# Optimization experiments

Hardware: AMD Instinct MI355X
Metric: run time of the kernel (lower is better)

## Reference

```python
import math
import jax, jax.numpy as jnp
from jax import lax

D_MODEL = 1024
BATCH = 1
SEQ = 16384
DEPTH = 2

GRID_W = 64
CTX_LEN = 256
HEAD_DIM = 64
ROPE_THETA = 10000.0
ROPE_FREQS = HEAD_DIM // 4
Q_BLOCK = 128
RMS_EPS = 1e-6

CONV_W = D_MODEL // 2
GQA_HEADS = 8
KV_HEADS = 2
GQA_W = GQA_HEADS * HEAD_DIM
KV_W = KV_HEADS * HEAD_DIM
EV_IN = 3 * CONV_W + GQA_W + 2 * KV_W
EV_SPLITS = [CONV_W, 2 * CONV_W, 3 * CONV_W, 3 * CONV_W + GQA_W, 3 * CONV_W + GQA_W + KV_W]
EV_KV_OFF = 3 * CONV_W + GQA_W
EV_OUT = CONV_W + GQA_W

S5_W = D_MODEL // 2
S5_GROUP_CH = 16
S5_GROUPS = S5_W // S5_GROUP_CH
S5_STATE = 64
S5_DT_MIN = 1e-3
S5_DT_MAX = 1e-1
DIFF_HEADS = 4
DIFF_W = DIFF_HEADS * 2 * HEAD_DIM
OD_IN = S5_W + 3 * DIFF_W
OD_SPLITS = [S5_W, S5_W + DIFF_W, S5_W + 2 * DIFF_W]
OD_K_OFF = S5_W + DIFF_W
OD_OUT = S5_W + DIFF_W

D_FF = 2816

N_EVEN = (DEPTH + 1) // 2
N_ODD = DEPTH // 2
F32 = jnp.float32


def rmsnorm(x, g, eps=RMS_EPS):
    xf = x.astype(F32)
    y = xf * lax.rsqrt(jnp.mean(xf * xf, axis=-1, keepdims=True) + eps)
    return (y * g.astype(F32)).astype(x.dtype)


def modulate(x, g, shift, scale):
    return rmsnorm(x, g) * (1 + scale) + shift


def dwconv3(x, w):
    xp = jnp.pad(x, ((0, 0), (1, 1), (0, 0)))
    return xp[:, :-2] * w[0] + xp[:, 1:-1] * w[1] + xp[:, 2:] * w[2]


def rope_tables(rows):
    row = jnp.repeat(jnp.arange(rows, dtype=F32), GRID_W)
    col = jnp.tile(jnp.arange(GRID_W, dtype=F32), rows)
    inv = ROPE_THETA ** (-jnp.arange(ROPE_FREQS, dtype=F32) / ROPE_FREQS)
    ang = jnp.concatenate([row[:, None] * inv, col[:, None] * inv], axis=-1)
    return jnp.cos(ang), jnp.sin(ang)


def apply_rope(x, cos, sin):
    half = x.shape[-1] // 2
    bshape = (1, x.shape[1]) + (1,) * (x.ndim - 3) + (half,)
    cs = cos.reshape(bshape)
    sn = sin.reshape(bshape)
    xf = x.astype(F32).reshape(x.shape[:-1] + (half, 2))
    xe, xo = xf[..., 0], xf[..., 1]
    out = jnp.stack([xe * cs - xo * sn, xe * sn + xo * cs], axis=-1)
    return out.reshape(x.shape).astype(x.dtype)


def _blocks(x):
    b, l = x.shape[:2]
    return jnp.moveaxis(x.reshape((b, l // Q_BLOCK, Q_BLOCK) + x.shape[2:]), 1, 0)


def _unblocks(y):
    nb, b, qb = y.shape[:3]
    return jnp.moveaxis(y, 0, 1).reshape((b, nb * qb) + y.shape[3:])


def gqa_attention(q, k, v):
    b, l, h, d = q.shape
    kvh = k.shape[2]
    qg = q.reshape(b, l, kvh, h // kvh, d)
    scale = d ** -0.5

    def one_block(qb):
        s = jnp.einsum('bqkgd,bskd->bkgqs', qb, k).astype(F32) * scale
        p = jax.nn.softmax(s, axis=-1).astype(v.dtype)
        return jnp.einsum('bkgqs,bskd->bqkgd', p, v)

    o = _unblocks(lax.map(one_block, _blocks(qg)))
    return o.reshape(b, l, h * d)


def diff_attention(q, k, v, lam):
    scale = q.shape[-1] ** -0.5

    def one_block(qb):
        s = jnp.einsum('bqhcd,bshcd->bhcqs', qb, k).astype(F32) * scale
        p = jax.nn.softmax(s, axis=-1)
        a = (p[:, :, 0] - lam * p[:, :, 1]).astype(v.dtype)
        return jnp.einsum('bhqs,bshe->bqhe', a, v)

    return _unblocks(lax.map(one_block, _blocks(q)))


def s5_discretise(a_re, a_im, log_dt, b_re, b_im):
    dt = jnp.exp(log_dt)[:, None]
    mag = jnp.exp(a_re * dt)
    ab_re = mag * jnp.cos(a_im * dt)
    ab_im = mag * jnp.sin(a_im * dt)
    nr, ni = ab_re - 1.0, ab_im
    den = a_re * a_re + a_im * a_im
    cr = ((nr * a_re + ni * a_im) / den)[..., None]
    ci = ((ni * a_re - nr * a_im) / den)[..., None]
    bb_re = cr * b_re - ci * b_im
    bb_im = cr * b_im + ci * b_re
    return ab_re, ab_im, bb_re, bb_im


def _complex_affine_combine(e1, e2):
    a1r, a1i, b1r, b1i = e1
    a2r, a2i, b2r, b2i = e2
    return (a2r * a1r - a2i * a1i,
            a2r * a1i + a2i * a1r,
            a2r * b1r - a2i * b1i + b2r,
            a2r * b1i + a2i * b1r + b2i)


def s5_scan(bu_re, bu_im, ab_re, ab_im, h0, reverse):
    if h0 is not None:
        h0r, h0i = h0
        edge = -1 if reverse else 0
        bu_re = bu_re.at[:, edge].add(ab_re * h0r - ab_im * h0i)
        bu_im = bu_im.at[:, edge].add(ab_re * h0i + ab_im * h0r)
    a_re = jnp.broadcast_to(ab_re, bu_re.shape)
    a_im = jnp.broadcast_to(ab_im, bu_im.shape)
    _, _, hr, hi = lax.associative_scan(_complex_affine_combine, (a_re, a_im, bu_re, bu_im),
                                        reverse=reverse, axis=1)
    return hr, hi


def s5_input(ug, bb_re, bb_im):
    return (jnp.einsum('blgh,gph->blgp', ug, bb_re), jnp.einsum('blgh,gph->blgp', ug, bb_im))


def s5_readout(hr, hi, c_re, c_im):
    b, l, g, _ = hr.shape
    y = jnp.einsum('gcp,blgp->blgc', c_re, hr) - jnp.einsum('gcp,blgp->blgc', c_im, hi)
    return y.reshape(b, l, g * c_re.shape[1])


def s5_glu(y, u, d_skip, glu_w):
    z = jax.nn.gelu(y + d_skip.astype(F32) * u.astype(F32)).astype(u.dtype)
    val, gate = jnp.split(z @ glu_w, 2, axis=-1)
    return val * jax.nn.sigmoid(gate)


def s5_bidirectional(u, uc, a_re, a_im, log_dt, b_re, b_im, c_re, c_im, d_skip, glu_w, ctx_out):
    b, l, _ = u.shape
    ug = u.astype(F32).reshape(b, l, S5_GROUPS, S5_GROUP_CH)
    ucg = uc.astype(F32).reshape(b, uc.shape[1], S5_GROUPS, S5_GROUP_CH)
    ys, ycs = [], []
    for direction in range(2):
        rev = direction == 1
        ab_re, ab_im, bb_re, bb_im = s5_discretise(
            a_re[direction].astype(F32), a_im[direction].astype(F32), log_dt[direction].astype(F32),
            b_re[direction].astype(F32), b_im[direction].astype(F32))
        cr, ci = c_re[direction].astype(F32), c_im[direction].astype(F32)
        hcr, hci = s5_scan(*s5_input(ucg, bb_re, bb_im), ab_re, ab_im, None, rev)
        edge = 0 if rev else -1
        hr, hi = s5_scan(*s5_input(ug, bb_re, bb_im), ab_re, ab_im, (hcr[:, edge], hci[:, edge]), rev)
        ys.append(s5_readout(hr, hi, cr, ci))
        if ctx_out:
            ycs.append(s5_readout(hcr, hci, cr, ci))
    y = s5_glu(ys[0] + ys[1], u, d_skip, glu_w)
    yc = s5_glu(ycs[0] + ycs[1], uc, d_skip, glu_w) if ctx_out else None
    return y, yc


def conv_ffn(h, w_up, conv_w, conv_b, w_down):
    u = dwconv3(h @ w_up, conv_w) + conv_b
    a, g = jnp.split(u, 2, axis=-1)
    return (a * jax.nn.silu(g)) @ w_down


def mixer_conv_gqa(h, hc, w_in, conv_w, q_g, k_g, w_out, cos, sin, ctx_out):
    b, l, _ = h.shape
    cl = hc.shape[1]
    gb, gc, hv, q, k, v = jnp.split(h @ w_in, EV_SPLITS, axis=-1)
    y_conv = gb * dwconv3(gc * hv, conv_w)
    q = apply_rope(rmsnorm(q.reshape(b, l, GQA_HEADS, HEAD_DIM), q_g), cos, sin)
    k = apply_rope(rmsnorm(k.reshape(b, l, KV_HEADS, HEAD_DIM), k_g), cos, sin)
    v = v.reshape(b, l, KV_HEADS, HEAD_DIM)
    if ctx_out:
        cgb, cgc, chv, cq, ck, cv = jnp.split(hc @ w_in, EV_SPLITS, axis=-1)
    else:
        ck, cv = jnp.split(hc @ w_in[:, EV_KV_OFF:], [KV_W], axis=-1)
    kc = rmsnorm(ck.reshape(b, cl, KV_HEADS, HEAD_DIM), k_g)
    vc = cv.reshape(b, cl, KV_HEADS, HEAD_DIM)
    y_att = gqa_attention(q, jnp.concatenate([kc, k], axis=1), jnp.concatenate([vc, v], axis=1))
    y = jnp.concatenate([y_conv, y_att], axis=-1) @ w_out
    if not ctx_out:
        return y, None
    yc_conv = cgb * dwconv3(cgc * chv, conv_w)
    qc = rmsnorm(cq.reshape(b, cl, GQA_HEADS, HEAD_DIM), q_g)
    yc_att = gqa_attention(qc, kc, vc)
    yc = jnp.concatenate([yc_conv, yc_att], axis=-1) @ w_out
    return y, yc


def mixer_s5_diff(h, hc, w_in, a_re, a_im, log_dt, b_re, b_im, c_re, c_im, d_skip, glu_w,
                  lam_q1, lam_k1, lam_q2, lam_k2, subln_g, w_out, cos, sin, lam_init, ctx_out):
    b, l, _ = h.shape
    cl = hc.shape[1]
    u, q, k, v = jnp.split(h @ w_in, OD_SPLITS, axis=-1)
    if ctx_out:
        uc, qc, kc, vc = jnp.split(hc @ w_in, OD_SPLITS, axis=-1)
    else:
        uc = hc @ w_in[:, :S5_W]
        kc, vc = jnp.split(hc @ w_in[:, OD_K_OFF:], 2, axis=-1)
    y_s5, yc_s5 = s5_bidirectional(u, uc, a_re, a_im, log_dt, b_re, b_im, c_re, c_im, d_skip, glu_w, ctx_out)

    lam = (jnp.exp(jnp.sum(lam_q1.astype(F32) * lam_k1.astype(F32)))
           - jnp.exp(jnp.sum(lam_q2.astype(F32) * lam_k2.astype(F32))) + lam_init)
    q = apply_rope(q.reshape(b, l, DIFF_HEADS, 2, HEAD_DIM), cos, sin)
    k = apply_rope(k.reshape(b, l, DIFF_HEADS, 2, HEAD_DIM), cos, sin)
    v = v.reshape(b, l, DIFF_HEADS, 2 * HEAD_DIM)
    kc = kc.reshape(b, cl, DIFF_HEADS, 2, HEAD_DIM)
    vc = vc.reshape(b, cl, DIFF_HEADS, 2 * HEAD_DIM)
    o = diff_attention(q, jnp.concatenate([kc, k], axis=1), jnp.concatenate([vc, v], axis=1), lam)
    y_att = (rmsnorm(o, subln_g) * (1.0 - lam_init)).reshape(b, l, DIFF_W)
    y = jnp.concatenate([y_s5, y_att], axis=-1) @ w_out
    if not ctx_out:
        return y, None
    oc = diff_attention(qc.reshape(b, cl, DIFF_HEADS, 2, HEAD_DIM), kc, vc, lam)
    yc_att = (rmsnorm(oc, subln_g) * (1.0 - lam_init)).reshape(b, cl, DIFF_W)
    yc = jnp.concatenate([yc_s5, yc_att], axis=-1) @ w_out
    return y, yc


def setup_inputs(seed: int = 0) -> dict:
    key = jax.random.key(seed)
    ks = iter(jax.random.split(key, 40))

    def nrm(shape, std):
        return std * jax.random.normal(next(ks), shape, F32)

    def gain(shape):
        return 1.0 + nrm(shape, 0.02)

    d, ne, no = D_MODEL, N_EVEN, N_ODD
    p = {}
    p['x'] = nrm((BATCH, SEQ, d), 1.0)
    p['c'] = nrm((BATCH, d), 1.0)
    p['ctx'] = nrm((BATCH, CTX_LEN, d), 1.0)
# ... rest of the reference not shown
```

## Files before the change

### kernel.hip

```cpp
#include <hip/hip_runtime.h>
#include <hip/hip_cooperative_groups.h>
#include <stdint.h>
#include <stdio.h>
namespace cg = cooperative_groups;

#define DI __device__ __forceinline__
typedef unsigned short u16;
typedef short bf16x8 __attribute__((ext_vector_type(8)));
typedef float f32x16 __attribute__((ext_vector_type(16)));
typedef float f32x4 __attribute__((ext_vector_type(4)));
typedef __bf16 bf2_t __attribute__((ext_vector_type(2)));
typedef float f2_t __attribute__((ext_vector_type(2)));

constexpr int DM = 1024;
constexpr int LSEQ = 16384;
constexpr int CTXN = 256;
constexpr int MT = LSEQ + CTXN;
constexpr int DFF = 2816;
constexpr int NCHUNK = MT / 64;
constexpr int LDS_BYTES = 77824;
#ifndef REP_A
#define REP_A 1
#endif
#ifndef REP_G
// ... 157 lines not shown
        xv[j].w += gg.w * (yv[j].w * rinv * g.w);
        *(float4*)(xo + j * 256 + lane * 4) = xv[j];
      }
    }
    if (HAS_H) {
      float ss = 0.f;
#pragma unroll
      for (int j = 0; j < 4; ++j) ss += xv[j].x * xv[j].x + xv[j].y * xv[j].y + xv[j].z * xv[j].z + xv[j].w * xv[j].w;
      ss = wsum(ss);
      const float rinv = rsqrtf(ss * (1.f / DM) + 1e-6f);
      const float* sh = modh + (size_t)(isc ? 6 : 0) * DM + shift_idx * DM;
      const float* sc = sh + DM;
#pragma unroll
      for (int j = 0; j < 4; ++j) {
        float4 g = *(const float4*)(gpre + j * 256 + lane * 4);
        float4 s1 = *(const float4*)(sh + j * 256 + lane * 4);
        float4 s2 = *(const float4*)(sc + j * 256 + lane * 4);
        float h0 = xv[j].x * rinv * g.x * (1.f + s2.x) + s1.x;
        float h1 = xv[j].y * rinv * g.y * (1.f + s2.y) + s1.y;
        float h2 = xv[j].z * rinv * g.z * (1.f + s2.z) + s1.z;
        float h3 = xv[j].w * rinv * g.w * (1.f + s2.w) + s1.w;
        uint2 o; o.x = pk2(h0, h1); o.y = pk2(h2, h3);
        *(uint2*)(Hout + (size_t)row * DM + j * 256 + lane * 4) = o;
      }
    }
  }
}

enum { EPI_SPLIT = 0, EPI_F32 = 1, EPI_GLU = 2, EPI_FFNUP = 3 };
struct GemmDesc {
  const u16* A; const u16* Bt; int lda; int K; int nN; int tm0; int nM;
  void* d0; void* d1; int ld0; int ld1; int split;
  const float* cw; const float* cb;
};

template <int MODE>
DI void gemm_tile(const GemmDesc& g, char* smem, int tmi, int tn) {
  const int tid = threadIdx.x, lane = tid & 63, w = tid >> 6, h = lane >> 5, l31 = lane & 31;
  const int wm = w >> 1, wn = w & 1;
  constexpr int ASZ = 256 * 80, BSZ = 128 * 80, STG = ASZ + BSZ;
  const u16* arow[4];
  int seq_base = 0, seq_len = MT, vrow0 = tmi * 256;
  if (MODE == EPI_FFNUP) {
    if (tmi < 2) { seq_base = 0; seq_len = CTXN; vrow0 = 254 * tmi - 1; }
    else { seq_base = CTXN; seq_len = LSEQ; vrow0 = 254 * (tmi - 2) - 1; }
  }
#pragma unroll
  for (int j = 0; j < 4; ++j) {
    int r = (tid + 256 * j) >> 2;
    int kc = (tid + 256 * j) & 3;
    if (MODE == EPI_FFNUP) {
      int v = vrow0 + r;
      arow[j] = (v >= 0 && v < seq_len) ? g.A + (size_t)(seq_base + v) * g.lda + kc * 8 : nullptr;
    } else {
      arow[j] = g.A + (size_t)(vrow0 + r) * g.lda + kc * 8;
    }
  }
  const u16* brow[2];
#pragma unroll
  for (int j = 0; j < 2; ++j) {
    int n = (tid + 256 * j) >> 2, kc = (tid + 256 * j) & 3;
    brow[j] = g.Bt + (size_t)(tn * 128 + n) * g.K + kc * 8;
  }
  f32x16 acc[4][2];
#pragma unroll
  for (int a = 0; a < 4; ++a)
#pragma unroll
    for (int b = 0; b < 2; ++b)
#pragma unroll
      for (int i = 0; i < 16; ++i) acc[a][b][i] = 0.f;

  uint4 ra[4], rb[2];
  const int nk = g.K >> 5;
  auto gload = [&](int kt) {
#pragma unroll
    for (int j = 0; j < 4; ++j) {
      if (MODE == EPI_FFNUP) {
        if (arow[j]) ra[j] = *(const uint4*)(arow[j] + kt * 32); else ra[j] = make_uint4(0, 0, 0, 0);
      } else ra[j] = *(const uint4*)(arow[j] + kt * 32);
    }
#pragma unroll
    for (int j = 0; j < 2; ++j) rb[j] = *(const uint4*)(brow[j] + kt * 32);
  };
  auto swrite = [&](int buf) {
    char* sa = smem + buf * STG;
#pragma unroll
    for (int j = 0; j < 4; ++j) { int c = tid + 256 * j; *(uint4*)(sa + (c >> 2) * 80 + (c & 3) * 16) = ra[j]; }
#pragma unroll
    for (int j = 0; j < 2; ++j) { int c = tid + 256 * j; *(uint4*)(sa + ASZ + (c >> 2) * 80 + (c & 3) * 16) = rb[j]; }
  };
  gload(0); swrite(0); __syncthreads();
  for (int kt = 0; kt < nk; ++kt) {
    if (kt + 1 < nk) gload(kt + 1);
    const char* sa = smem + (kt & 1) * STG + (wm * 128 + l31) * 80 + h * 16;
    const char* sb = smem + (kt & 1) * STG + ASZ + (wn * 64 + l31) * 80 + h * 16;
#pragma unroll
    for (int ks = 0; ks < 2; ++ks) {
      bf16x8 af[4], bf[2];
#pragma unroll
      for (int mi = 0; mi < 4; ++mi) af[mi] = *(const bf16x8*)(sa + mi * 32 * 80 + ks * 32);
#pragma unroll
      for (int ni = 0; ni < 2; ++ni) bf[ni] = *(const bf16x8*)(sb + ni * 32 * 80 + ks * 32);
#pragma unroll
      for (int mi = 0; mi < 4; ++mi)
#pragma unroll
        for (int ni = 0; ni < 2; ++ni) acc[mi][ni] = MFMA32(af[mi], bf[ni], acc[mi][ni]);
    }
    if (kt + 1 < nk) swrite((kt + 1) & 1);
    __syncthreads();
  }
  const int rbase = tmi * 256 + wm * 128;
  const int cbase = tn * 128 + wn * 64;
  if (MODE == EPI_SPLIT) {
#pragma unroll
    for (int mi = 0; mi < 4; ++mi)
#pragma unroll
      for (int ni = 0; ni < 2; ++ni) {
        const int col = cbase + ni * 32 + l31;
        u16* dst; int ld, cc;
        if (col < g.split) { dst = (u16*)g.d0; ld = g.ld0; cc = col; } else { dst = (u16*)g.d1; ld = g.ld1; cc = col - g.split; }
#pragma unroll
        for (int i = 0; i < 16; ++i) {
          const int row = rbase + mi * 32 + crow(i, h);
          dst[(size_t)row * ld + cc] = f2bf(acc[mi][ni][i]);
        }
      }
  } else if (MODE == EPI_F32) {
    float* dst = (float*)g.d0;
#pragma unroll
    for (int mi = 0; mi < 4; ++mi)
#pragma unroll
      for (int ni = 0; ni < 2; ++ni) {
        const int col = cbase + ni * 32 + l31;
#pragma unroll
        for (int i = 0; i < 16; ++i) {
          const int row = rbase + mi * 32 + crow(i, h);
          dst[(size_t)row * g.ld0 + col] = acc[mi][ni][i];
        }
      }
  } else if (MODE == EPI_GLU) {
    u16* dst = (u16*)g.d0;
    const int col = (tn * 2 + wn) * 32 + l31;
#pragma unroll
    for (int mi = 0; mi < 4; ++mi)
#pragma unroll
      for (int i = 0; i < 16; ++i) {
        const int row = rbase + mi * 32 + crow(i, h);
        float v = acc[mi][0][i] * sigmoid_f(acc[mi][1][i]);
        dst[(size_t)row * g.ld0 + col] = f2bf(v);
      }
  } else {
    constexpr int TS = 536;
#pragma unroll
    for (int mi = 0; mi < 4; ++mi)
#pragma unroll
      for (int ni = 0; ni < 2; ++ni) {
        const int c = wn * 64 + ni * 32 + l31;
#pragma unroll
        for (int q = 0; q < 4; ++q) {
          const int r = wm * 128 + mi * 32 + 8 * q + 4 * h;
          uint2 v; v.x = pk2(acc[mi][ni][4 * q], acc[mi][ni][4 * q + 1]); v.y = pk2(acc[mi][ni][4 * q + 2], acc[mi][ni][4 * q + 3]);
          *(uint2*)(smem + c * TS + r * 2) = v;
        }
      }
    __syncthreads();
    {
      const int c = tid & 63, rq = tid >> 6;
      const int fa = tn * 64 + c, fg = DFF + fa;
      const float wa0 = g.cw[fa], wa1 = g.cw[2 * DFF + fa], wa2 = g.cw[4 * DFF + fa], ba = g.cb[fa];
      const float wg0 = g.cw[fg], wg1 = g.cw[2 * DFF + fg], wg2 = g.cw[4 * DFF + fg], bg = g.cb[fg];
      const u16* ta = (const u16*)(smem + c * TS);
      const u16* tg = (const u16*)(smem + (64 + c) * TS);
      int rs = rq * 64, re = rs + 64;
      if (rs < 1) rs = 1;
      if (re > 255) re = 255;
      float ap = bf2f(ta[rs - 1]), ac = bf2f(ta[rs]);
      float gp = bf2f(tg[rs - 1]), gc = bf2f(tg[rs]);
      u16* dst = (u16*)g.d0;
      for (int r = rs; r < re; ++r) {
        float an = bf2f(ta[r + 1]), gn = bf2f(tg[r + 1]);
        int v = vrow0 + r;
        if (v < seq_len) {
          float av = wa0 * ap + wa1 * ac + wa2 * an + ba;
          float gv = wg0 * gp + wg1 * gc + wg2 * gn + bg;
          dst[(size_t)(seq_base + v) * DFF + fa] = f2bf(av * silu_f(gv));
        }
        ap = ac; ac = an; gp = gc; gc = gn;
      }
    }
    __syncthreads();
  }
}

template <int MODE>
DI void phase_gemm(const GemmDesc& g, char* smem) {
  const int ntiles = g.nM * g.nN;
  for (int t0 = blockIdx.x; t0 < ntiles * REP_G; t0 += gridDim.x) {
    const int t = t0 % ntiles;
    const int tm = g.tm0 + t / g.nN, tn = t % g.nN;
    gemm_tile<MODE>(g, smem, tm, tn);
  }
}

DI void rope_angles(int row, int i, float& cs, float& sn) {
  const int pos = row - CTXN;
  const int rr = pos >> 6, cc = pos & 63;
  const int fi = i & 15;
  const float inv = exp2f(-(float)fi * (13.287712379549449f / 16.f));
  const float ang = (float)((i < 16) ? rr : cc) * inv;
  sincosf(ang, &sn, &cs);
}

DI void qk_prep(const u16* __restrict__ src, int lds, int coff, int nheads, u16* __restrict__ dst, const float* gnorm  ,
                float oscale, int row0) {
  const int lane = threadIdx.x & 63, hh = lane >> 5, i = lane & 31;
  const int wid = blockIdx.x * 4 + (threadIdx.x >> 6), nw = gridDim.x * 4;
  const int npair = nheads >> 1;
  const int nitems = (MT - row0) * npair;
  for (int it = wid; it < nitems; it += nw) {
    const int row = row0 + it / npair, head = (it % npair) * 2 + hh;
    unsigned v = *(const unsigned*)(src + (size_t)row * lds + coff + head * 64 + 2 * i);
    float e = bflo(v), o = bfhi(v);
    if (gnorm) {
      float ss = hsum32(e * e + o * o);
      float rinv = rsqrtf(ss * (1.f / 64.f) + 1e-6f);
      e = e * rinv * gnorm[2 * i]; o = o * rinv * gnorm[2 * i + 1];
    }
    if (row >= CTXN) {
      float cs, sn; rope_angles(row, i, cs, sn);
      float e2 = e * cs - o * sn, o2 = e * sn + o * cs;
      e = e2; o = o2;
    }
// ... 38 lines not shown
  const int nitems = MT * 4;
  for (int it = wid; it < nitems; it += nw) {
    const int row = it >> 2, c = ((it & 3) * 64 + lane) * 2;
    const bool first = (row == 0) || (row == CTXN), last = (row == CTXN - 1) || (row == MT - 1);
    const u16* gr = G + (size_t)row * 1536;
    unsigned gb = *(const unsigned*)(gr + c);
    unsigned c1 = *(const unsigned*)(gr + 512 + c), v1 = *(const unsigned*)(gr + 1024 + c);
    float m1a = bflo(c1) * bflo(v1), m1b = bfhi(c1) * bfhi(v1);
    float m0a = 0.f, m0b = 0.f, m2a = 0.f, m2b = 0.f;
    if (!first) {
      unsigned c0 = *(const unsigned*)(gr - 1536 + 512 + c), v0 = *(const unsigned*)(gr - 1536 + 1024 + c);
      m0a = bflo(c0) * bflo(v0); m0b = bfhi(c0) * bfhi(v0);
    }
    if (!last) {
      unsigned c2 = *(const unsigned*)(gr + 1536 + 512 + c), v2 = *(const unsigned*)(gr + 1536 + 1024 + c);
      m2a = bflo(c2) * bflo(v2); m2b = bfhi(c2) * bfhi(v2);
    }
    const float* cw = p.ev_conv_w;
    float ya = bflo(gb) * (cw[c] * m0a + cw[512 + c] * m1a + cw[1024 + c] * m2a);
    float yb = bfhi(gb) * (cw[c + 1] * m0b + cw[512 + c + 1] * m1b + cw[1024 + c + 1] * m2b);
    *(unsigned*)(A2 + (size_t)row * DM + c) = pk2(ya, yb);
  }
}

DI int kperm(int r) { return (r & 0x13) | ((r & 4) << 1) | ((r & 8) >> 1); }

template <int DV, int NCOMP>
DI void attn_task(char* smem, const u16* __restrict__ Qb, const u16* __restrict__ Kb, const u16* __restrict__ Vt,
                  int qh, int kslot, int q0w, int kh0, int vhead, int nkt, u16* __restrict__ A2, int ocol,
                  float lam, float lam_init, const float* __restrict__ subln) {
  const int tid = threadIdx.x, lane = tid & 63, w = tid >> 6, h = lane >> 5, l31 = lane & 31;
  constexpr int KT = 64 * 144;
  constexpr int STG = NCOMP * KT + DV * 144;
  constexpr int NKC = NCOMP * 2, NVC = DV / 32;
  constexpr int NDB = DV / 32;
  bf16x8 qf[4];
  {
    const u16* qp = Qb + ((size_t)qh * MT + q0w + l31) * 64 + h * 8;
#pragma unroll
    for (int ks = 0; ks < 4; ++ks) qf[ks] = *(const bf16x8*)(qp + ks * 16);
  }
  f32x16 O[NDB];
#pragma unroll
  for (int d = 0; d < NDB; ++d)
#pragma unroll
    for (int i = 0; i < 16; ++i) O[d][i] = 0.f;
  float m = -1e30f, lsum = 0.f;
  uint4 kreg[NKC], vreg[NVC];
  auto gload = [&](int kt) {
#pragma unroll
    for (int j = 0; j < NKC; ++j) {
      const int c = tid + 256 * j, comp = c >> 9, key = (c & 511) >> 3, part = c & 7;
      kreg[j] = *(const uint4*)(Kb + ((size_t)(kh0 + comp) * MT + kt * 64 + key) * 64 + part * 8);
    }
#pragma unroll
    for (int j = 0; j < NVC; ++j) {
      const int c = tid + 256 * j, d = c >> 3, part = c & 7;
      vreg[j] = *(const uint4*)(Vt + ((size_t)vhead * DV + d) * MT + kt * 64 + part * 8);
    }
  };
  auto swrite = [&](int buf) {
    char* sb = smem + buf * STG;
#pragma unroll
    for (int j = 0; j < NKC; ++j) {
      const int c = tid + 256 * j, comp = c >> 9, key = (c & 511) >> 3, part = c & 7;
      *(uint4*)(sb + comp * KT + key * 144 + part * 16) = kreg[j];
    }
#pragma unroll
    for (int j = 0; j < NVC; ++j) {
      const int c = tid + 256 * j, d = c >> 3, part = c & 7;
      *(uint4*)(sb + NCOMP * KT + d * 144 + part * 16) = vreg[j];
    }
  };
  gload(0); swrite(0); __syncthreads();
  for (int kt = 0; kt < nkt; ++kt) {
    if (kt + 1 < nkt) gload(kt + 1);
    const char* sb = smem + (kt & 1) * STG;
    const char* kp = sb + kslot * KT + kperm(l31) * 144 + h * 16;
    f32x16 S0, S1;
#pragma unroll
    for (int i = 0; i < 16; ++i) { S0[i] = 0.f; S1[i] = 0.f; }
#pragma unroll
    for (int ks = 0; ks < 4; ++ks) {
      bf16x8 a0 = *(const bf16x8*)(kp + ks * 32);
      bf16x8 a1 = *(const bf16x8*)(kp + 32 * 144 + ks * 32);
      S0 = MFMA32(a0, qf[ks], S0);
      S1 = MFMA32(a1, qf[ks], S1);
    }
    float mx = S0[0];
#pragma unroll
    for (int i = 1; i < 16; ++i) mx = fmaxf(mx, S0[i]);
#pragma unroll
    for (int i = 0; i < 16; ++i) mx = fmaxf(mx, S1[i]);
    mx = fmaxf(mx, __shfl_xor(mx, 32));
    const float mnew = fmaxf(m, mx);
    if (__any(mnew > m)) {
      const float alpha = __builtin_amdgcn_exp2f(m - mnew);
      lsum *= alpha;
#pragma unroll
      for (int d = 0; d < NDB; ++d)
#pragma unroll
        for (int i = 0; i < 16; ++i) O[d][i] *= alpha;
      m = mnew;
    }
    float ps = 0.f;
#pragma unroll
    for (int i = 0; i < 16; ++i) { S0[i] = __builtin_amdgcn_exp2f(S0[i] - m); ps += S0[i]; }
#pragma unroll
    for (int i = 0; i < 16; ++i) { S1[i] = __builtin_amdgcn_exp2f(S1[i] - m); ps += S1[i]; }
    lsum += ps;
    bf16x8 pf[4];
#pragma unroll
    for (int s = 0; s < 2; ++s) {
      uint4 a, b;
      a.x = pk2(S0[8 * s], S0[8 * s + 1]); a.y = pk2(S0[8 * s + 2], S0[8 * s + 3]);
      a.z = pk2(S0[8 * s + 4], S0[8 * s + 5]); a.w = pk2(S0[8 * s + 6], S0[8 * s + 7]);
      b.x = pk2(S1[8 * s], S1[8 * s + 1]); b.y = pk2(S1[8 * s + 2], S1[8 * s + 3]);
      b.z = pk2(S1[8 * s + 4], S1[8 * s + 5]); b.w = pk2(S1[8 * s + 6], S1[8 * s + 7]);
      pf[s] = __builtin_bit_cast(bf16x8, a);
      pf[2 + s] = __builtin_bit_cast(bf16x8, b);
    }
    const char* vp = sb + NCOMP * KT + l31 * 144 + h * 16;
#pragma unroll
    for (int kk = 0; kk < 4; ++kk)
#pragma unroll
      for (int d = 0; d < NDB; ++d) {
        bf16x8 vf = *(const bf16x8*)(vp + d * 32 * 144 + kk * 32);
        O[d] = MFMA32(vf, pf[kk], O[d]);
      }
    if (kt + 1 < nkt) swrite((kt + 1) & 1);
    __syncthreads();
  }
  const float ltot = lsum + __shfl_xor(lsum, 32);
  const float inv = 1.f / ltot;
  const int row = q0w + l31;
  if (NCOMP == 1) {
#pragma unroll
    for (int d = 0; d < NDB; ++d)
#pragma unroll
      for (int q = 0; q < 4; ++q) {
        const int dd = d * 32 + 8 * q + 4 * h;
        uint2 v; v.x = pk2(O[d][4 * q] * inv, O[d][4 * q + 1] * inv); v.y = pk2(O[d][4 * q + 2] * inv, O[d][4 * q + 3] * inv);
        *(uint2*)(A2 + (size_t)row * DM + ocol + dd) = v;
      }
  } else {
    float* ox = (float*)smem;
    const int ql = (w >> 1) * 32 + l31;
    if (w & 1) {
#pragma unroll
      for (int d = 0; d < NDB; ++d)
#pragma unroll
        for (int q = 0; q < 4; ++q) {
          const int dd = d * 32 + 8 * q + 4 * h;
          float4 v = make_float4(O[d][4 * q] * inv, O[d][4 * q + 1] * inv, O[d][4 * q + 2] * inv, O[d][4 * q + 3] * inv);
          *(float4*)(ox + ql * 132 + dd) = v;
        }
    }
    __syncthreads();
    if (!(w & 1)) {
      float ss = 0.f;
#pragma unroll
      for (int d = 0; d < NDB; ++d)
#pragma unroll
// ... 205 lines not shown
    const u16* G = p.big; const u16* QKV = p.big + (size_t)MT * 1536;
    for (int rep = 0; rep < REP_O; ++rep) {
    qk_prep(QKV, 768, 0, 8, Qb, p.ev_q_norm, 0.125f * LOG2E, 0);
    qk_prep(QKV, 768, 512, 2, Kb, p.ev_k_norm, 1.f, 0);
    v_transpose(QKV, 768, 640, 128, Vt, smem);
    gated_conv(p, G, A2);
    }
  } PHASE_END

  PHASE_BEGIN(4) {
    const int w = threadIdx.x >> 6;
    const int nlat = 8 * 128, nctx = 8 * 2;
    for (int t0 = blockIdx.x; t0 < (nlat + nctx) * REP_A; t0 += gridDim.x) {
      const int t = t0 % (nlat + nctx);
      int head, q0, nkt;
      if (t < nlat) { head = t & 7; q0 = CTXN + (t >> 3) * 128; nkt = NCHUNK; }
      else { int tt = t - nlat; head = tt & 7; q0 = (tt >> 3) * 128; nkt = CTXN / 64; }
      attn_task<64, 1>(smem, Qb, Kb, Vt, head, 0, q0 + 32 * w, head >> 2, head >> 2, nkt, A2, 512 + head * 64, 0.f, 0.f, nullptr);
    }
  } PHASE_END

  PHASE_BEGIN(5) {
    GemmDesc g{}; g.A = A2; g.Bt = p.wt_out0; g.lda = DM; g.K = DM; g.nN = 8; g.tm0 = 0; g.nM = 65;
    g.d0 = p.Y; g.ld0 = DM;
    phase_gemm<EPI_F32>(g, smem);
  } PHASE_END

  PHASE_BEGIN(6)
    for (int rep = 0; rep < REP_O; ++rep) phase_rows<true, true>(p, 0, MT, p.ctx, p.x, p.xctx, p.out, p.Y, mod0, 2, p.norm_post, mod0, 3, p.norm_pre + DM, p.H);
  PHASE_END

  PHASE_BEGIN(7) {
    GemmDesc g{}; g.A = p.H; g.Bt = p.wt_up0; g.lda = DM; g.K = DM; g.nN = 44; g.tm0 = 0; g.nM = 67;
    g.d0 = p.big; g.cw = p.ffn_conv_w; g.cb = p.ffn_conv_b;
    phase_gemm<EPI_FFNUP>(g, smem);
  } PHASE_END

  PHASE_BEGIN(8) {
    GemmDesc g{}; g.A = p.big; g.Bt = p.wt_dn0; g.lda = DFF; g.K = DFF; g.nN = 8; g.tm0 = 0; g.nM = 65;
    g.d0 = p.Y; g.ld0 = DM;
    phase_gemm<EPI_F32>(g, smem);
  } PHASE_END

  PHASE_BEGIN(9)
    phase_rows<true, true>(p, 0, MT, p.xctx, p.out, p.xctx, p.out, p.Y, mod0, 5, p.norm_post + DM, mod1, 0, p.norm_pre + 2 * DM, p.H);
  PHASE_END

  u16* U1 = p.big;
  u16* QKV1 = p.big + (size_t)MT * 512;
  u16* Z = p.big + (size_t)MT * 2048;

  PHASE_BEGIN(10) {
    GemmDesc g{}; g.A = p.H; g.Bt = p.wt_in1; g.lda = DM; g.K = DM; g.nN = 16; g.tm0 = 0; g.nM = 65;
    g.d0 = U1; g.ld0 = 512; g.d1 = QKV1; g.ld1 = 1536; g.split = 512;
    phase_gemm<EPI_SPLIT>(g, smem);
  } PHASE_END

  PHASE_BEGIN(11) {
    for (int rep = 0; rep < REP_O; ++rep) {
    qk_prep(QKV1, 1536, 0, 8, Qb, nullptr, 0.125f * LOG2E, CTXN);
    qk_prep(QKV1, 1536, 512, 8, Kb, nullptr, 1.f, 0);
    v_transpose(QKV1, 1536, 1024, 512, Vt, smem);
    }
    for (int t0 = blockIdx.x; t0 < 16 * NCHUNK * REP_S; t0 += gridDim.x) { const int t = t0 % (16 * NCHUNK); s5_task<false>(p, smem, t & 15, t >> 4, U1, Z); }
  } PHASE_END

  PHASE_BEGIN(12) {
// ... 6 lines not shown
      lam = expf(s1) - expf(s2) + 0.35550906759f;
    }
    const int w = threadIdx.x >> 6;
    for (int t0 = blockIdx.x; t0 < 4 * 256 * REP_A; t0 += gridDim.x) {
      const int t = t0 & 1023;
      const int head = t & 3, q0 = CTXN + (t >> 2) * 64;
      attn_task<128, 2>(smem, Qb, Kb, Vt, head * 2 + (w & 1), w & 1, q0 + 32 * (w >> 1), head * 2, head, NCHUNK, A2, 512 + head * 128,
                        lam, 0.35550906759f, p.subln);
    }
  } PHASE_END

  PHASE_BEGIN(13) {
    for (int t0 = blockIdx.x; t0 < 16 * (NCHUNK - 4) * REP_S; t0 += gridDim.x) { const int t = t0 % (16 * (NCHUNK - 4)); s5_task<true>(p, smem, t & 15, 4 + (t >> 4), U1, Z); }
  } PHASE_END

  PHASE_BEGIN(14) {
    GemmDesc g{}; g.A = Z; g.Bt = p.wt_glu; g.lda = 512; g.K = 512; g.nN = 8; g.tm0 = 1; g.nM = 64;
    g.d0 = A2; g.ld0 = DM;
    phase_gemm<EPI_GLU>(g, smem);
  } PHASE_END

  PHASE_BEGIN(15) {
    GemmDesc g{}; g.A = A2; g.Bt = p.wt_out1; g.lda = DM; g.K = DM; g.nN = 8; g.tm0 = 1; g.nM = 64;
    g.d0 = p.Y; g.ld0 = DM;
    phase_gemm<EPI_F32>(g, smem);
  } PHASE_END

  PHASE_BEGIN(16)
    phase_rows<true, true>(p, CTXN, MT, p.xctx, p.out, p.xctx, p.out, p.Y, mod1, 2, p.norm_post + 2 * DM, mod1, 3, p.norm_pre + 3 * DM, p.H);
  PHASE_END

  PHASE_BEGIN(17) {
    GemmDesc g{}; g.A = p.H; g.Bt = p.wt_up1; g.lda = DM; g.K = DM; g.nN = 44; g.tm0 = 2; g.nM = 65;
    g.d0 = p.big; g.cw = p.ffn_conv_w + 3 * 2 * DFF; g.cb = p.ffn_conv_b + 2 * DFF;
    phase_gemm<EPI_FFNUP>(g, smem);
  } PHASE_END

  PHASE_BEGIN(18) {
    GemmDesc g{}; g.A = p.big; g.Bt = p.wt_dn1; g.lda = DFF; g.K = DFF; g.nN = 8; g.tm0 = 1; g.nM = 64;
    g.d0 = p.Y; g.ld0 = DM;
    phase_gemm<EPI_F32>(g, smem);
  } PHASE_END

  PHASE_BEGIN(19)
    phase_rows<true, false>(p, CTXN, MT, p.xctx, p.out, p.xctx, p.out, p.Y, mod1, 5, p.norm_post + 3 * DM, nullptr, 0, nullptr, nullptr);
  PHASE_END
}

extern "C" void kernel_launch(void* const* d_in, const int* in_sizes, int n_in, void* d_out, int out_size, void* d_ws,
                              size_t ws_size, hipStream_t stream) {
  static int grid_blocks = 0;
  if (!grid_blocks) {
    hipFuncSetAttribute((const void*)fwd_megakernel, hipFuncAttributeMaxDynamicSharedMemorySize, LDS_BYTES);
    int dev = 0, cus = 0, per_cu = 0;
    hipGetDevice(&dev);
    hipDeviceGetAttribute(&cus, hipDeviceAttributeMultiprocessorCount, dev);
    hipOccupancyMaxActiveBlocksPerMultiprocessor(&per_cu, fwd_megakernel, 256, LDS_BYTES);
    if (per_cu > 2) per_cu = 2;
    grid_blocks = cus * per_cu;
  }
  Params p{};
  const float* const* in = (const float* const*)d_in;
  p.x = in[0]; p.c = in[1]; p.ctx = in[2]; p.c_ctx = in[3]; p.mod_w = in[4]; p.mod_b = in[5]; p.norm_pre = in[6]; p.norm_post = in[7];
  p.ffn_w_up = in[8]; p.ffn_conv_w = in[9]; p.ffn_conv_b = in[10]; p.ffn_w_down = in[11];
  p.ev_w_in = in[12]; p.ev_conv_w = in[13]; p.ev_q_norm = in[14]; p.ev_k_norm = in[15]; p.ev_w_out = in[16];
  p.od_w_in = in[17]; p.a_re = in[18]; p.a_im = in[19]; p.log_dt = in[20]; p.b_re = in[21]; p.b_im = in[22]; p.c_re = in[23]; p.c_im = in[24];
  p.d_skip = in[25]; p.glu_w = in[26]; p.lam_q1 = in[27]; p.lam_k1 = in[28]; p.lam_q2 = in[29]; p.lam_k2 = in[30]; p.subln = in[31]; p.od_w_out = in[32];
// ... 28 lines not shown
```

Measured before the change: 4.288 ms.

## Use direct global-to-LDS DMA with XOR swizzle, coalesced epilogues, grouped tile order

The GEMM tile drops the register-staged double buffer and uses a three-stage pipeline of global_load_lds DMA into an XOR-swizzled 64-byte-row LDS layout, with explicit vmcnt waits and raw barriers. Epilogues are restaged through per-wave LDS so stores are wide and coalesced. The FFN-up conv epilogue is vectorised to 8 columns per thread, and out-of-range rows read a zero row instead of branching. Tiles are scheduled in groups of 8 M-tiles for L2 reuse, and attention K/V loads are rewritten with fixed registers and a sched barrier. The risks are reliance on the zero row in the barrier buffer, LDS capacity and hazards from the hand-written waits.

```diff
diff --git a/kernel.hip b/kernel.hip
--- a/kernel.hip
+++ b/kernel.hip
@@ -213,36 +213,34 @@
   const u16* A; const u16* Bt; int lda; int K; int nN; int tm0; int nM;
   void* d0; void* d1; int ld0; int ld1; int split;
   const float* cw; const float* cb;
+  const u16* zrow;
 };
 
 template <int MODE>
 DI void gemm_tile(const GemmDesc& g, char* smem, int tmi, int tn) {
   const int tid = threadIdx.x, lane = tid & 63, w = tid >> 6, h = lane >> 5, l31 = lane & 31;
   const int wm = w >> 1, wn = w & 1;
-  constexpr int ASZ = 256 * 80, BSZ = 128 * 80, STG = ASZ + BSZ;
-  const u16* arow[4];
+  constexpr int ASZ = 256 * 64, BSZ = 128 * 64, STG = ASZ + BSZ;
   int seq_base = 0, seq_len = MT, vrow0 = tmi * 256;
   if (MODE == EPI_FFNUP) {
     if (tmi < 2) { seq_base = 0; seq_len = CTXN; vrow0 = 254 * tmi - 1; }
     else { seq_base = CTXN; seq_len = LSEQ; vrow0 = 254 * (tmi - 2) - 1; }
   }
+  const int gkc = ((tid & 3) ^ ((tid >> 4) & 3)) * 8;
+  const u16* arow[4];
 #pragma unroll
   for (int j = 0; j < 4; ++j) {
-    int r = (tid + 256 * j) >> 2;
-    int kc = (tid + 256 * j) & 3;
+    const int r = (tid >> 2) + 64 * j;
     if (MODE == EPI_FFNUP) {
-      int v = vrow0 + r;
-      arow[j] = (v >= 0 && v < seq_len) ? g.A + (size_t)(seq_base + v) * g.lda + kc * 8 : nullptr;
+      const int v = vrow0 + r;
+      arow[j] = (v >= 0 && v < seq_len) ? g.A + (size_t)(seq_base + v) * g.lda + gkc : g.zrow + gkc;
     } else {
-      arow[j] = g.A + (size_t)(vrow0 + r) * g.lda + kc * 8;
+      arow[j] = g.A + (size_t)(vrow0 + r) * g.lda + gkc;
     }
   }
   const u16* brow[2];
 #pragma unroll
-  for (int j = 0; j < 2; ++j) {
-    int n = (tid + 256 * j) >> 2, kc = (tid + 256 * j) & 3;
-    brow[j] = g.Bt + (size_t)(tn * 128 + n) * g.K + kc * 8;
-  }
+  for (int j = 0; j < 2; ++j) brow[j] = g.Bt + (size_t)(tn * 128 + (tid >> 2) + 64 * j) * g.K + gkc;
   f32x16 acc[4][2];
 #pragma unroll
   for (int a = 0; a < 4; ++a)
@@ -251,134 +249,165 @@
 #pragma unroll
       for (int i = 0; i < 16; ++i) acc[a][b][i] = 0.f;
 
-  uint4 ra[4], rb[2];
   const int nk = g.K >> 5;
-  auto gload = [&](int kt) {
-#pragma unroll
-    for (int j = 0; j < 4; ++j) {
-      if (MODE == EPI_FFNUP) {
-        if (arow[j]) ra[j] = *(const uint4*)(arow[j] + kt * 32); else ra[j] = make_uint4(0, 0, 0, 0);
-      } else ra[j] = *(const uint4*)(arow[j] + kt * 32);
-    }
-#pragma unroll
-    for (int j = 0; j < 2; ++j) rb[j] = *(const uint4*)(brow[j] + kt * 32);
-  };
-  auto swrite = [&](int buf) {
-    char* sa = smem + buf * STG;
-#pragma unroll
-    for (int j = 0; j < 4; ++j) { int c = tid + 256 * j; *(uint4*)(sa + (c >> 2) * 80 + (c & 3) * 16) = ra[j]; }
-#pragma unroll
-    for (int j = 0; j < 2; ++j) { int c = tid + 256 * j; *(uint4*)(sa + ASZ + (c >> 2) * 80 + (c & 3) * 16) = rb[j]; }
-  };
-  gload(0); swrite(0); __syncthreads();
-  for (int kt = 0; kt < nk; ++kt) {
-    if (kt + 1 < nk) gload(kt + 1);
-    const char* sa = smem + (kt & 1) * STG + (wm * 128 + l31) * 80 + h * 16;
-    const char* sb = smem + (kt & 1) * STG + ASZ + (wn * 64 + l31) * 80 + h * 16;
-#pragma unroll
-    for (int ks = 0; ks < 2; ++ks) {
-      bf16x8 af[4], bf[2];
-#pragma unroll
-      for (int mi = 0; mi < 4; ++mi) af[mi] = *(const bf16x8*)(sa + mi * 32 * 80 + ks * 32);
-#pragma unroll
-      for (int ni = 0; ni < 2; ++ni) bf[ni] = *(const bf16x8*)(sb + ni * 32 * 80 + ks * 32);
-#pragma unroll
-      for (int mi = 0; mi < 4; ++mi)
-#pragma unroll
-        for (int ni = 0; ni < 2; ++ni) acc[mi][ni] = MFMA32(af[mi], bf[ni], acc[mi][ni]);
-    }
-    if (kt + 1 < nk) swrite((kt + 1) & 1);
-    __syncthreads();
-  }
+  char* dma_dst = smem + (w * 64) * 16;
+#define G_DMA(kt, stg) { char* d_ = dma_dst + (stg) * STG; \
+    __builtin_amdgcn_global_load_lds((const unsigned*)(arow[0] + (kt) * 32), (unsigned*)(d_), 16, 0, 0); \
+    __builtin_amdgcn_global_load_lds((const unsigned*)(arow[1] + (kt) * 32), (unsigned*)(d_ + 4096), 16, 0, 0); \
+    __builtin_amdgcn_global_load_lds((const unsigned*)(arow[2] + (kt) * 32), (unsigned*)(d_ + 8192), 16, 0, 0); \
+    __builtin_amdgcn_global_load_lds((const unsigned*)(arow[3] + (kt) * 32), (unsigned*)(d_ + 12288), 16, 0, 0); \
+    __builtin_amdgcn_global_load_lds((const unsigned*)(brow[0] + (kt) * 32), (unsigned*)(d_ + ASZ), 16, 0, 0); \
+    __builtin_amdgcn_global_load_lds((const unsigned*)(brow[1] + (kt) * 32), (unsigned*)(d_ + ASZ + 4096), 16, 0, 0); }
+  const int sw = (l31 >> 2) & 3;
+  const int aoff0 = (wm * 128 + l31) * 64 + ((h ^ sw) * 16);
+  const int aoff1 = (wm * 128 + l31) * 64 + (((2 + h) ^ sw) * 16);
+  const int boff0 = ASZ + (wn * 64 + l31) * 64 + ((h ^ sw) * 16);
+  const int boff1 = ASZ + (wn * 64 + l31) * 64 + (((2 + h) ^ sw) * 16);
+#define G_COMPUTE(stg) { const char* sb_ = smem + (stg) * STG; \
+    _Pragma("unroll") for (int ks = 0; ks < 2; ++ks) { \
+      bf16x8 af[4], bf[2]; \
+      _Pragma("unroll") for (int mi = 0; mi < 4; ++mi) af[mi] = *(const bf16x8*)(sb_ + (ks ? aoff1 : aoff0) + mi * 32 * 64); \
+      _Pragma("unroll") for (int ni = 0; ni < 2; ++ni) bf[ni] = *(const bf16x8*)(sb_ + (ks ? boff1 : boff0) + ni * 32 * 64); \
+      _Pragma("unroll") for (int mi = 0; mi < 4; ++mi) \
+        _Pragma("unroll") for (int ni = 0; ni < 2; ++ni) acc[mi][ni] = MFMA32(af[mi], bf[ni], acc[mi][ni]); \
+    } }
+#define RAW_BARRIER() { asm volatile("s_waitcnt lgkmcnt(0)" ::: "memory"); __builtin_amdgcn_s_barrier(); }
+  G_DMA(0, 0);
+  G_DMA(1, 1);
+  int stg = 0;
+  for (int kt = 0; kt < nk - 1; ++kt) {
+    asm volatile("s_waitcnt vmcnt(6)" ::: "memory");
+    RAW_BARRIER();
+    if (kt + 2 < nk) { const int s2 = (stg == 0) ? 2 : stg - 1; G_DMA(kt + 2, s2); }
+    G_COMPUTE(stg);
+    stg = (stg == 2) ? 0 : stg + 1;
+  }
+  asm volatile("s_waitcnt vmcnt(0)" ::: "memory");
+  RAW_BARRIER();
+  G_COMPUTE(stg);
+  __syncthreads();
   const int rbase = tmi * 256 + wm * 128;
   const int cbase = tn * 128 + wn * 64;
-  if (MODE == EPI_SPLIT) {
-#pragma unroll
-    for (int mi = 0; mi < 4; ++mi)
-#pragma unroll
-      for (int ni = 0; ni < 2; ++ni) {
-        const int col = cbase + ni * 32 + l31;
-        u16* dst; int ld, cc;
-        if (col < g.split) { dst = (u16*)g.d0; ld = g.ld0; cc = col; } else { dst = (u16*)g.d1; ld = g.ld1; cc = col - g.split; }
-#pragma unroll
-        for (int i = 0; i < 16; ++i) {
-          const int row = rbase + mi * 32 + crow(i, h);
-          dst[(size_t)row * ld + cc] = f2bf(acc[mi][ni][i]);
-        }
-      }
-  } else if (MODE == EPI_F32) {
+  char* wl = smem + w * 19456;
+  if (MODE == EPI_F32) {
     float* dst = (float*)g.d0;
-#pragma unroll
-    for (int mi = 0; mi < 4; ++mi)
-#pragma unroll
-      for (int ni = 0; ni < 2; ++ni) {
-        const int col = cbase + ni * 32 + l31;
-#pragma unroll
-        for (int i = 0; i < 16; ++i) {
-          const int row = rbase + mi * 32 + crow(i, h);
-          dst[(size_t)row * g.ld0 + col] = acc[mi][ni][i];
-        }
-      }
+    float* lf = (float*)wl;
+#pragma unroll
+    for (int mi = 0; mi < 4; ++mi) {
+#pragma unroll
+      for (int ni = 0; ni < 2; ++ni)
+#pragma unroll
+        for (int i = 0; i < 16; ++i) lf[crow(i, h) * 68 + ni * 32 + l31] = acc[mi][ni][i];
+#pragma unroll
+      for (int it = 0; it < 8; ++it) {
+        const int r = it * 4 + (lane >> 4), c4 = (lane & 15) * 4;
+        float4 v = *(const float4*)(lf + r * 68 + c4);
+        *(float4*)(dst + (size_t)(rbase + mi * 32 + r) * g.ld0 + cbase + c4) = v;
+      }
+    }
+  } else if (MODE == EPI_SPLIT) {
+    u16* dst; int ld, cc;
+    if (cbase < g.split) { dst = (u16*)g.d0; ld = g.ld0; cc = cbase; } else { dst = (u16*)g.d1; ld = g.ld1; cc = cbase - g.split; }
+    u16* lh = (u16*)wl;
+#pragma unroll
+    for (int mi = 0; mi < 4; ++mi) {
+#pragma unroll
+      for (int ni = 0; ni < 2; ++ni)
+#pragma unroll
+        for (int i = 0; i < 16; ++i) lh[crow(i, h) * 72 + ni * 32 + l31] = f2bf(acc[mi][ni][i]);
+#pragma unroll
+      for (int it = 0; it < 4; ++it) {
+        const int r = it * 8 + (lane >> 3), c8 = (lane & 7) * 8;
+        uint4 v = *(const uint4*)(lh + r * 72 + c8);
+        *(uint4*)(dst + (size_t)(rbase + mi * 32 + r) * ld + cc + c8) = v;
+      }
+    }
   } else if (MODE == EPI_GLU) {
     u16* dst = (u16*)g.d0;
-    const int col = (tn * 2 + wn) * 32 + l31;
+    const int col0 = (tn * 2 + wn) * 32;
+    u16* lh = (u16*)wl;
+#pragma unroll
+    for (int mi = 0; mi < 4; ++mi) {
+#pragma unroll
+      for (int i = 0; i < 16; ++i) lh[crow(i, h) * 40 + l31] = f2bf(acc[mi][0][i] * sigmoid_f(acc[mi][1][i]));
+#pragma unroll
+      for (int it = 0; it < 2; ++it) {
+        const int r = it * 16 + (lane >> 2), c8 = (lane & 3) * 8;
+        uint4 v = *(const uint4*)(lh + r * 40 + c8);
+        *(uint4*)(dst + (size_t)(rbase + mi * 32 + r) * g.ld0 + col0 + c8) = v;
+      }
+    }
+  } else {
+    u16* T = (u16*)smem;
 #pragma unroll
     for (int mi = 0; mi < 4; ++mi)
 #pragma unroll
-      for (int i = 0; i < 16; ++i) {
-        const int row = rbase + mi * 32 + crow(i, h);
-        float v = acc[mi][0][i] * sigmoid_f(acc[mi][1][i]);
-        dst[(size_t)row * g.ld0 + col] = f2bf(v);
-      }
-  } else {
-    constexpr int TS = 536;
-#pragma unroll
-    for (int mi = 0; mi < 4; ++mi)
-#pragma unroll
-      for (int ni = 0; ni < 2; ++ni) {
-        const int c = wn * 64 + ni * 32 + l31;
-#pragma unroll
-        for (int q = 0; q < 4; ++q) {
-          const int r = wm * 128 + mi * 32 + 8 * q + 4 * h;
-          uint2 v; v.x = pk2(acc[mi][ni][4 * q], acc[mi][ni][4 * q + 1]); v.y = pk2(acc[mi][ni][4 * q + 2], acc[mi][ni][4 * q + 3]);
-          *(uint2*)(smem + c * TS + r * 2) = v;
-        }
-      }
+      for (int ni = 0; ni < 2; ++ni)
+#pragma unroll
+        for (int i = 0; i < 16; ++i)
+          T[(wm * 128 + mi * 32 + crow(i, h)) * 136 + wn * 64 + ni * 32 + l31] = f2bf(acc[mi][ni][i]);
     __syncthreads();
     {
-      const int c = tid & 63, rq = tid >> 6;
-      const int fa = tn * 64 + c, fg = DFF + fa;
-      const float wa0 = g.cw[fa], wa1 = g.cw[2 * DFF + fa], wa2 = g.cw[4 * DFF + fa], ba = g.cb[fa];
-      const float wg0 = g.cw[fg], wg1 = g.cw[2 * DFF + fg], wg2 = g.cw[4 * DFF + fg], bg = g.cb[fg];
-      const u16* ta = (const u16*)(smem + c * TS);
-      const u16* tg = (const u16*)(smem + (64 + c) * TS);
-      int rs = rq * 64, re = rs + 64;
-      if (rs < 1) rs = 1;
-      if (re > 255) re = 255;
-      float ap = bf2f(ta[rs - 1]), ac = bf2f(ta[rs]);
-      float gp = bf2f(tg[rs - 1]), gc = bf2f(tg[rs]);
+      const int cg8 = (tid & 7) * 8, r0 = (tid >> 3) * 8;
+      const int fa = tn * 64 + cg8, fg = DFF + fa;
+      float wa[3][8], wg[3][8], ba[8], bg[8];
+#pragma unroll
+      for (int q = 0; q < 3; ++q)
+#pragma unroll
+        for (int e = 0; e < 8; e += 4) {
+          float4 x = *(const float4*)(g.cw + q * 2 * DFF + fa + e); wa[q][e] = x.x; wa[q][e + 1] = x.y; wa[q][e + 2] = x.z; wa[q][e + 3] = x.w;
+          float4 y = *(const float4*)(g.cw + q * 2 * DFF + fg + e); wg[q][e] = y.x; wg[q][e + 1] = y.y; wg[q][e + 2] = y.z; wg[q][e + 3] = y.w;
+        }
+#pragma unroll
+      for (int e = 0; e < 8; e += 4) {
+        float4 x = *(const float4*)(g.cb + fa + e); ba[e] = x.x; ba[e + 1] = x.y; ba[e + 2] = x.z; ba[e + 3] = x.w;
+        float4 y = *(const float4*)(g.cb + fg + e); bg[e] = y.x; bg[e + 1] = y.y; bg[e + 2] = y.z; bg[e + 3] = y.w;
+      }
+      float ap[8], ac[8], an[8], gp[8], gc[8], gn[8];
+      auto ld8 = [&](int r, int coff, float* o) {
+        uint4 v = *(const uint4*)(T + r * 136 + coff);
+        o[0] = bflo(v.x); o[1] = bfhi(v.x); o[2] = bflo(v.y); o[3] = bfhi(v.y); o[4] = bflo(v.z); o[5] = bfhi(v.z); o[6] = bflo(v.w); o[7] = bfhi(v.w);
+      };
+      const int rm1 = (r0 > 0) ? r0 - 1 : 0;
+      ld8(rm1, cg8, ap); ld8(rm1, 64 + cg8, gp);
+      ld8(r0, cg8, ac); ld8(r0, 64 + cg8, gc);
       u16* dst = (u16*)g.d0;
-      for (int r = rs; r < re; ++r) {
-        float an = bf2f(ta[r + 1]), gn = bf2f(tg[r + 1]);
-        int v = vrow0 + r;
-        if (v < seq_len) {
-          float av = wa0 * ap + wa1 * ac + wa2 * an + ba;
-          float gv = wg0 * gp + wg1 * gc + wg2 * gn + bg;
-          dst[(size_t)(seq_base + v) * DFF + fa] = f2bf(av * silu_f(gv));
+#pragma unroll
+      for (int rr = 0; rr < 8; ++rr) {
+        const int r = r0 + rr;
+        const int rn = (r < 255) ? r + 1 : 255;
+        ld8(rn, cg8, an); ld8(rn, 64 + cg8, gn);
+        const int v = vrow0 + r;
+        if (r >= 1 && r <= 254 && v < seq_len) {
+          float o[8];
+#pragma unroll
+          for (int e = 0; e < 8; ++e) {
+            const float av = wa[0][e] * ap[e] + wa[1][e] * ac[e] + wa[2][e] * an[e] + ba[e];
+            const float gv = wg[0][e] * gp[e] + wg[1][e] * gc[e] + wg[2][e] * gn[e] + bg[e];
+            o[e] = av * silu_f(gv);
+          }
+          uint4 ov; ov.x = pk2(o[0], o[1]); ov.y = pk2(o[2], o[3]); ov.z = pk2(o[4], o[5]); ov.w = pk2(o[6], o[7]);
+          *(uint4*)(dst + (size_t)(seq_base + v) * DFF + fa) = ov;
         }
-        ap = ac; ac = an; gp = gc; gc = gn;
-      }
-    }
-    __syncthreads();
-  }
+#pragma unroll
+        for (int e = 0; e < 8; ++e) { ap[e] = ac[e]; ac[e] = an[e]; gp[e] = gc[e]; gc[e] = gn[e]; }
+      }
+    }
+  }
+  __syncthreads();
 }
 
 template <int MODE>
 DI void phase_gemm(const GemmDesc& g, char* smem) {
   const int ntiles = g.nM * g.nN;
-  for (int t0 = blockIdx.x; t0 < ntiles * REP_G; t0 += gridDim.x) {
-    const int t = t0 % ntiles;
-    const int tm = g.tm0 + t / g.nN, tn = t % g.nN;
+  const int per = gridDim.x >> 3;
+  const int slot = (blockIdx.x & 7) * per + (blockIdx.x >> 3);
+  for (int q0 = slot; q0 < ntiles * REP_G; q0 += gridDim.x) {
+    const int q = q0 % ntiles;
+    const int gm = q / (8 * g.nN);
+    const int rows = min(8, g.nM - 8 * gm);
+    const int ql = q - gm * 8 * g.nN;
+    const int tn = ql / rows, tm = g.tm0 + gm * 8 + ql % rows;
     gemm_tile<MODE>(g, smem, tm, tn);
   }
 }
@@ -483,7 +512,6 @@
   const int tid = threadIdx.x, lane = tid & 63, w = tid >> 6, h = lane >> 5, l31 = lane & 31;
   constexpr int KT = 64 * 144;
   constexpr int STG = NCOMP * KT + DV * 144;
-  constexpr int NKC = NCOMP * 2, NVC = DV / 32;
   constexpr int NDB = DV / 32;
   bf16x8 qf[4];
   {
@@ -497,35 +525,28 @@
 #pragma unroll
     for (int i = 0; i < 16; ++i) O[d][i] = 0.f;
   float m = -1e30f, lsum = 0.f;
-  uint4 kreg[NKC], vreg[NVC];
-  auto gload = [&](int kt) {
-#pragma unroll
-    for (int j = 0; j < NKC; ++j) {
-      const int c = tid + 256 * j, comp = c >> 9, key = (c & 511) >> 3, part = c & 7;
-      kreg[j] = *(const uint4*)(Kb + ((size_t)(kh0 + comp) * MT + kt * 64 + key) * 64 + part * 8);
-    }
-#pragma unroll
-    for (int j = 0; j < NVC; ++j) {
-      const int c = tid + 256 * j, d = c >> 3, part = c & 7;
-      vreg[j] = *(const uint4*)(Vt + ((size_t)vhead * DV + d) * MT + kt * 64 + part * 8);
-    }
-  };
-  auto swrite = [&](int buf) {
-    char* sb = smem + buf * STG;
-#pragma unroll
-    for (int j = 0; j < NKC; ++j) {
-      const int c = tid + 256 * j, comp = c >> 9, key = (c & 511) >> 3, part = c & 7;
-      *(uint4*)(sb + comp * KT + key * 144 + part * 16) = kreg[j];
-    }
-#pragma unroll
-    for (int j = 0; j < NVC; ++j) {
-      const int c = tid + 256 * j, d = c >> 3, part = c & 7;
-      *(uint4*)(sb + NCOMP * KT + d * 144 + part * 16) = vreg[j];
-    }
-  };
-  gload(0); swrite(0); __syncthreads();
+  uint4 kr0, kr1, kr2, kr3, vr0, vr1, vr2, vr3;
+  kr2 = kr3 = vr2 = vr3 = make_uint4(0, 0, 0, 0);
+  const int skey = (tid & 511) >> 3, spart = tid & 7;
+  const u16* kg = Kb + ((size_t)kh0 * MT + skey) * 64 + spart * 8;
+  const u16* vg = Vt + ((size_t)vhead * DV + (tid >> 3)) * MT + spart * 8;
+  const int ksl = skey * 144 + spart * 16;
+  const int vsl = NCOMP * KT + (tid >> 3) * 144 + spart * 16;
+#define A_LOAD(kt) { \
+    kr0 = *(const uint4*)(kg + (size_t)(kt) * 64 * 64); kr1 = *(const uint4*)(kg + (size_t)(kt) * 64 * 64 + 32 * 64); \
+    if (NCOMP == 2) { kr2 = *(const uint4*)(kg + (size_t)MT * 64 + (size_t)(kt) * 64 * 64); kr3 = *(const uint4*)(kg + (size_t)MT * 64 + (size_t)(kt) * 64 * 64 + 32 * 64); } \
+    vr0 = *(const uint4*)(vg + (kt) * 64); vr1 = *(const uint4*)(vg + (size_t)32 * MT + (kt) * 64); \
+    if (DV == 128) { vr2 = *(const uint4*)(vg + (size_t)64 * MT + (kt) * 64); vr3 = *(const uint4*)(vg + (size_t)96 * MT + (kt) * 64); } }
+#define A_WRITE(buf) { char* sb_ = smem + (buf) * STG; \
+    *(uint4*)(sb_ + ksl) = kr0; *(uint4*)(sb_ + ksl + 32 * 144) = kr1; \
+    if (NCOMP == 2) { *(uint4*)(sb_ + KT + ksl) = kr2; *(uint4*)(sb_ + KT + ksl + 32 * 144) = kr3; } \
+    *(uint4*)(sb_ + vsl) = vr0; *(uint4*)(sb_ + vsl + 32 * 144) = vr1; \
+    if (DV == 128) { *(uint4*)(sb_ + vsl + 64 * 144) = vr2; *(uint4*)(sb_ + vsl + 96 * 144) = vr3; } }
+  A_LOAD(0); A_WRITE(0); __syncthreads();
   for (int kt = 0; kt < nkt; ++kt) {
-    if (kt + 1 < nkt) gload(kt + 1);
+    const int ktn = (kt + 1 < nkt) ? kt + 1 : kt;
+    A_LOAD(ktn);
+    __builtin_amdgcn_sched_barrier(0);
     const char* sb = smem + (kt & 1) * STG;
     const char* kp = sb + kslot * KT + kperm(l31) * 144 + h * 16;
     f32x16 S0, S1;
@@ -562,14 +583,14 @@
     lsum += ps;
     bf16x8 pf[4];
 #pragma unroll
-    for (int s = 0; s < 2; ++s) {
+    for (int s2 = 0; s2 < 2; ++s2) {
       uint4 a, b;
-      a.x = pk2(S0[8 * s], S0[8 * s + 1]); a.y = pk2(S0[8 * s + 2], S0[8 * s + 3]);
-      a.z = pk2(S0[8 * s + 4], S0[8 * s + 5]); a.w = pk2(S0[8 * s + 6], S0[8 * s + 7]);
-      b.x = pk2(S1[8 * s], S1[8 * s + 1]); b.y = pk2(S1[8 * s + 2], S1[8 * s + 3]);
-      b.z = pk2(S1[8 * s + 4], S1[8 * s + 5]); b.w = pk2(S1[8 * s + 6], S1[8 * s + 7]);
-      pf[s] = __builtin_bit_cast(bf16x8, a);
-      pf[2 + s] = __builtin_bit_cast(bf16x8, b);
+      a.x = pk2(S0[8 * s2], S0[8 * s2 + 1]); a.y = pk2(S0[8 * s2 + 2], S0[8 * s2 + 3]);
+      a.z = pk2(S0[8 * s2 + 4], S0[8 * s2 + 5]); a.w = pk2(S0[8 * s2 + 6], S0[8 * s2 + 7]);
+      b.x = pk2(S1[8 * s2], S1[8 * s2 + 1]); b.y = pk2(S1[8 * s2 + 2], S1[8 * s2 + 3]);
+      b.z = pk2(S1[8 * s2 + 4], S1[8 * s2 + 5]); b.w = pk2(S1[8 * s2 + 6], S1[8 * s2 + 7]);
+      pf[s2] = __builtin_bit_cast(bf16x8, a);
+      pf[2 + s2] = __builtin_bit_cast(bf16x8, b);
     }
     const char* vp = sb + NCOMP * KT + l31 * 144 + h * 16;
 #pragma unroll
@@ -579,7 +600,7 @@
         bf16x8 vf = *(const bf16x8*)(vp + d * 32 * 144 + kk * 32);
         O[d] = MFMA32(vf, pf[kk], O[d]);
       }
-    if (kt + 1 < nkt) swrite((kt + 1) & 1);
+    A_WRITE((kt + 1) & 1);
     __syncthreads();
   }
   const float ltot = lsum + __shfl_xor(lsum, 32);
@@ -851,7 +872,7 @@
 
   PHASE_BEGIN(7) {
     GemmDesc g{}; g.A = p.H; g.Bt = p.wt_up0; g.lda = DM; g.K = DM; g.nN = 44; g.tm0 = 0; g.nM = 67;
-    g.d0 = p.big; g.cw = p.ffn_conv_w; g.cb = p.ffn_conv_b;
+    g.d0 = p.big; g.cw = p.ffn_conv_w; g.cb = p.ffn_conv_b; g.zrow = (const u16*)(p.bar + 1024);
     phase_gemm<EPI_FFNUP>(g, smem);
   } PHASE_END
 
@@ -924,7 +945,7 @@
 
   PHASE_BEGIN(17) {
     GemmDesc g{}; g.A = p.H; g.Bt = p.wt_up1; g.lda = DM; g.K = DM; g.nN = 44; g.tm0 = 2; g.nM = 65;
-    g.d0 = p.big; g.cw = p.ffn_conv_w + 3 * 2 * DFF; g.cb = p.ffn_conv_b + 2 * DFF;
+    g.d0 = p.big; g.cw = p.ffn_conv_w + 3 * 2 * DFF; g.cb = p.ffn_conv_b + 2 * DFF; g.zrow = (const u16*)(p.bar + 1024);
     phase_gemm<EPI_FFNUP>(g, smem);
   } PHASE_END
 
```

After: 4.045 ms. -5.6%, faster.
